# Optimization experiments

Hardware: AMD Instinct MI355X
Metric: run time of the kernel (lower is better)

Reference implementation:

```python
import math
import jax, jax.numpy as jnp
from jax import lax


D_MODEL = 1024
BATCH = 8
SEQ = 8192
DEPTH = 2

GRID_W = 64
CTX_LEN = 256
N_BRANCH = 4
BR_WIDTH = 256
MLA_HEADS = 4
MLA_NOPE = 64
MLA_ROPE = 32
MLA_V = 64
MLA_Q_LORA = 256
MLA_KV_LORA = 128
GMLP_GROUPS = 4
GMLP_CHUNK = 128
DIFF_HEADS = 4
DIFF_D = 32
DN_HEADS = 4
DN_DK = 64
DN_DV = 64
DN_CONV = 3
DN_CHUNK = 64

Q_BLOCK = 128
ROPE_BASE = 10000.0
LN_EPS = 1e-6
DEEPNORM_ALPHA = (2 * DEPTH) ** 0.25
DEEPNORM_BETA = (8 * DEPTH) ** -0.25

MLA_COLS = MLA_Q_LORA + MLA_KV_LORA + MLA_ROPE
GMLP_COLS = 2 * BR_WIDTH
DIFF_COLS = 3 * DIFF_HEADS * 2 * DIFF_D
DN_COLS = 3 * BR_WIDTH + 4 * DN_HEADS
GATE_COLS = N_BRANCH * BR_WIDTH
IN_COLS = MLA_COLS + GMLP_COLS + DIFF_COLS + DN_COLS + GATE_COLS
IN_SPLITS = [MLA_COLS, MLA_COLS + GMLP_COLS, MLA_COLS + GMLP_COLS + DIFF_COLS,
             MLA_COLS + GMLP_COLS + DIFF_COLS + DN_COLS]


def layer_norm(x):
    xf = x.astype(jnp.float32)
    mu = jnp.mean(xf, -1, keepdims=True)
    var = jnp.mean(jnp.square(xf - mu), -1, keepdims=True)
    return ((xf - mu) * lax.rsqrt(var + LN_EPS)).astype(x.dtype)


def rms_norm(x, g):
    xf = x.astype(jnp.float32)
    return (xf * lax.rsqrt(jnp.mean(xf * xf, -1, keepdims=True) + LN_EPS)).astype(x.dtype) * g


def l2_normalize(x):
    xf = x.astype(jnp.float32)
    return (xf * lax.rsqrt(jnp.sum(xf * xf, -1, keepdims=True) + LN_EPS)).astype(x.dtype)


def axial_angles(n, rot_dim):
    rows = n // GRID_W
    row = jnp.repeat(jnp.arange(rows, dtype=jnp.float32), GRID_W)
    col = jnp.tile(jnp.arange(GRID_W, dtype=jnp.float32), rows)
    axis_dim = rot_dim // 2
    inv_freq = ROPE_BASE ** (-jnp.arange(0, axis_dim, 2, dtype=jnp.float32) / axis_dim)
    return row[:, None] * inv_freq, col[:, None] * inv_freq


def rope_1d(x, ang):
    cos = jnp.cos(ang)[None, :, None, :].astype(x.dtype)
    sin = jnp.sin(ang)[None, :, None, :].astype(x.dtype)
    x1, x2 = jnp.split(x, 2, axis=-1)
    return jnp.concatenate([x1 * cos - x2 * sin, x2 * cos + x1 * sin], -1)


def rope_2d(x, angles):
    ang_row, ang_col = angles
    xr, xc = jnp.split(x, 2, axis=-1)
    return jnp.concatenate([rope_1d(xr, ang_row), rope_1d(xc, ang_col)], -1)


def sweep_query_blocks(fn, *qs):
    b, t = qs[0].shape[:2]
    nb = t // Q_BLOCK
    blocks = tuple(jnp.swapaxes(q.reshape(b, nb, Q_BLOCK, *q.shape[2:]), 0, 1) for q in qs)
    out = lax.map(lambda blk: fn(*blk), blocks)
    return jnp.swapaxes(out, 0, 1).reshape(b, t, *out.shape[3:])


def softmax_probs(q, k, scale):
    s = jnp.einsum('bqhd,bkhd->bhqk', q, k).astype(jnp.float32) * scale
    return jax.nn.softmax(s, axis=-1)


def mla_project(p, q_norm, w_uq, kv_norm, w_ukv, angles):
    b, t = p.shape[:2]
    cq, ckv, kr = jnp.split(p, [MLA_Q_LORA, MLA_Q_LORA + MLA_KV_LORA], -1)
    q = (rms_norm(cq, q_norm) @ w_uq).reshape(b, t, MLA_HEADS, MLA_NOPE + MLA_ROPE)
    q_nope, q_rope = jnp.split(q, [MLA_NOPE], -1)
    kv = (rms_norm(ckv, kv_norm) @ w_ukv).reshape(b, t, MLA_HEADS, MLA_NOPE + MLA_V)
    k_nope, v = jnp.split(kv, [MLA_NOPE], -1)
    kr = kr[:, :, None, :]
    if angles is not None:
        q_rope = rope_2d(q_rope, angles)
        kr = rope_2d(kr, angles)
    q = jnp.concatenate([q_nope, q_rope], -1)
    k = jnp.concatenate([k_nope, jnp.broadcast_to(kr, (b, t, MLA_HEADS, MLA_ROPE))], -1)
    return q, k, v


def mla_branch(px, pc, angles, q_norm, w_uq, kv_norm, w_ukv, need_ctx):
    b, t = px.shape[:2]
    qx, kx, vx = mla_project(px, q_norm, w_uq, kv_norm, w_ukv, angles)
    qc, kc, vc = mla_project(pc, q_norm, w_uq, kv_norm, w_ukv, None)
    scale = (MLA_NOPE + MLA_ROPE) ** -0.5

    def attend(k, v):
        def block(qb):
            p = softmax_probs(qb, k, scale).astype(v.dtype)
            return jnp.einsum('bhqk,bkhd->bqhd', p, v)
        return block

    k_all = jnp.concatenate([kx, kc], 1)
    v_all = jnp.concatenate([vx, vc], 1)
    yx = sweep_query_blocks(attend(k_all, v_all), qx).reshape(b, t, BR_WIDTH)
    yc = sweep_query_blocks(attend(kc, vc), qc).reshape(b, pc.shape[1], BR_WIDTH) if need_ctx else None
    return yx, yc


def gmlp_branch(p, ln_g, w_s, b_s):
    b, t = p.shape[:2]
    z = jax.nn.gelu(p)
    u, v = jnp.split(z, 2, -1)
    v = layer_norm(v) * ln_g
    v = v.reshape(b, t // GMLP_CHUNK, GMLP_CHUNK, GMLP_GROUPS, BR_WIDTH // GMLP_GROUPS)
    v = jnp.einsum('gpq,bnqgc->bnpgc', w_s, v) + b_s.T[:, :, None]
    return u * v.reshape(b, t, BR_WIDTH)


def diff_project(p, angles):
    b, t = p.shape[:2]
    q, k, v = jnp.split(p, [2 * DIFF_HEADS * DIFF_D, 4 * DIFF_HEADS * DIFF_D], -1)
    q = q.reshape(b, t, DIFF_HEADS, 2, DIFF_D)
    k = k.reshape(b, t, DIFF_HEADS, 2, DIFF_D)
    q1, q2, k1, k2 = q[..., 0, :], q[..., 1, :], k[..., 0, :], k[..., 1, :]
    if angles is not None:
        q1, q2, k1, k2 = (rope_2d(a, angles) for a in (q1, q2, k1, k2))
    return q1, q2, k1, k2, v.reshape(b, t, DIFF_HEADS, 2 * DIFF_D)


def diff_branch(px, pc, angles, lq1, lk1, lq2, lk2, norm_g, lam_init, need_ctx):
    b, t = px.shape[:2]
    lam = (jnp.exp(jnp.sum((lq1 * lk1).astype(jnp.float32)))
           - jnp.exp(jnp.sum((lq2 * lk2).astype(jnp.float32))) + lam_init)
    scale = DIFF_D ** -0.5
    q1x, q2x, k1x, k2x, vx = diff_project(px, angles)
    q1c, q2c, k1c, k2c, vc = diff_project(pc, None)

    def attend(k1, k2, v):
        def block(q1b, q2b):
            p = softmax_probs(q1b, k1, scale) - lam * softmax_probs(q2b, k2, scale)
            return jnp.einsum('bhqk,bkhd->bqhd', p.astype(v.dtype), v)
        return block

    def finish(o):
        return (rms_norm(o, norm_g) * (1.0 - lam_init)).reshape(o.shape[0], o.shape[1], BR_WIDTH)

    k1_all = jnp.concatenate([k1x, k1c], 1)
    k2_all = jnp.concatenate([k2x, k2c], 1)
    v_all = jnp.concatenate([vx, vc], 1)
    yx = finish(sweep_query_blocks(attend(k1_all, k2_all, v_all), q1x, q2x))
    yc = finish(sweep_query_blocks(attend(k1c, k2c, vc), q1c, q2c)) if need_ctx else None
    return yx, yc


def short_conv(x, w):
    t = x.shape[1]
    pad = DN_CONV // 2
    xp = jnp.pad(x, ((0, 0), (pad, pad), (0, 0)))
    y = xp[:, 0:t] * w[0]
    for i in range(1, DN_CONV):
        y = y + xp[:, i:i + t] * w[i]
    return y


def dn_prep(p, conv_w, a_log, dt_bias):
    b, t = p.shape[:2]
    qkv, a, bb = jnp.split(p, [3 * BR_WIDTH, 3 * BR_WIDTH + 2 * DN_HEADS], -1)
    qkv = jax.nn.silu(short_conv(qkv, conv_w))
    q, k, v = jnp.split(qkv, 3, -1)
    q = l2_normalize(q.reshape(b, t, DN_HEADS, DN_DK)) * (DN_DK ** -0.5)
    k = l2_normalize(k.reshape(b, t, DN_HEADS, DN_DK))
    v = v.reshape(b, t, DN_HEADS, DN_DV)
    a = a.reshape(b, t, 2, DN_HEADS).astype(jnp.float32)
    bb = bb.reshape(b, t, 2, DN_HEADS).astype(jnp.float32)
    g = -jnp.exp(a_log.astype(jnp.float32)) * jax.nn.softplus(a + dt_bias.astype(jnp.float32))
    beta = jax.nn.sigmoid(bb)
    return q, k, v, g, beta


def gated_delta_chunked(q, k, v, g, beta, s0):
    b, t, h, _ = q.shape
    dv = v.shape[-1]
    n = t // DN_CHUNK

    def chunked(a):
        a = a.astype(jnp.float32).reshape(b, n, DN_CHUNK, h, *a.shape[3:])
        return jnp.moveaxis(a, (1, 3), (0, 2))

    qc, kc, vc, gc, bc = chunked(q), chunked(k), chunked(v), chunked(g), chunked(beta)
    gam = jnp.cumsum(gc, -1)
    idx = jnp.arange(DN_CHUNK)
    incl = idx[:, None] >= idx[None, :]
    strict = idx[:, None] > idx[None, :]
    decay = jnp.exp(jnp.where(incl, gam[..., :, None] - gam[..., None, :], -jnp.inf))
    kb = kc * bc[..., None]
    a_mat = jnp.where(strict, jnp.einsum('nbhid,nbhjd->nbhij', kb, kc) * decay, 0.0)
    m = a_mat + jnp.eye(DN_CHUNK, dtype=jnp.float32)
    u = lax.linalg.triangular_solve(m, vc * bc[..., None], left_side=True, lower=True, unit_diagonal=True)
    w = lax.linalg.triangular_solve(m, kb * jnp.exp(gam)[..., None], left_side=True, lower=True,
                                    unit_diagonal=True)
    qk = jnp.where(incl, jnp.einsum('nbhid,nbhjd->nbhij', qc, kc) * decay, 0.0)
    q_dec = qc * jnp.exp(gam)[..., None]
    k_dec = kc * jnp.exp(gam[..., -1:] - gam)[..., None]
    last = jnp.exp(gam[..., -1])

    def step(s, xs):
        u_i, w_i, qk_i, qd_i, kd_i, last_i = xs
        v_new = u_i - jnp.einsum('bhcd,bhde->bhce', w_i, s)
        o_i = jnp.einsum('bhcd,bhde->bhce', qd_i, s) + jnp.einsum('bhij,bhje->bhie', qk_i, v_new)
        s = s * last_i[..., None, None] + jnp.einsum('bhcd,bhce->bhde', kd_i, v_new)
        return s, o_i

    s, o = lax.scan(step, s0.astype(jnp.float32), (u, w, qk, q_dec, k_dec, last))
    o = jnp.moveaxis(o, (0, 2), (1, 3)).reshape(b, t, h, dv)
    return o, s


def run_direction(q, k, v, g, beta, s0, d):
    if d == 0:
        return gated_delta_chunked(q, k, v, g[:, :, 0], beta[:, :, 0], s0)
    fl = lambda a: jnp.flip(a, 1)
    o, s = gated_delta_chunked(fl(q), fl(k), fl(v), fl(g[:, :, 1]), fl(beta[:, :, 1]), s0)
    return fl(o), s


def deltanet_branch(px, pc, conv_w, a_log, dt_bias, norm_g, need_ctx):
    b, t = px.shape[:2]
    qx, kx, vx, gx, bx = dn_prep(px, conv_w, a_log, dt_bias)
    qc, kc, vc, gcx, bcx = dn_prep(pc, conv_w, a_log, dt_bias)
    s0 = jnp.zeros((b, DN_HEADS, DN_DK, DN_DV), jnp.float32)
    oc_f, sc_f = run_direction(qc, kc, vc, gcx, bcx, s0, 0)
    oc_b, sc_b = run_direction(qc, kc, vc, gcx, bcx, s0, 1)
    ox_f, _ = run_direction(qx, kx, vx, gx, bx, sc_f, 0)
    ox_b, _ = run_direction(qx, kx, vx, gx, bx, sc_b, 1)

    def finish(o):
        return rms_norm(o.astype(px.dtype), norm_g).reshape(o.shape[0], o.shape[1], BR_WIDTH)

# ... rest of the reference not shown
```

## Files before the change

### kernel.hip

```cpp
#include <hip/hip_runtime.h>
#include <hip/hip_cooperative_groups.h>
#include <cstdio>
#include <cstdint>
namespace cg = cooperative_groups;
#ifndef EXP_ATTN2
#define EXP_ATTN2 0
#endif
#ifndef EXP_SCAN2
#define EXP_SCAN2 0
#endif
#ifndef EXP_DNL2
#define EXP_DNL2 0
#endif
#ifndef EXP_SYNC
#define EXP_SYNC 0
#endif
#ifndef EXP_WIN2
#define EXP_WIN2 0
#endif
#ifndef EXP_ROWS2
#define EXP_ROWS2 0
#endif
#ifndef EXP_GATE2
#define EXP_GATE2 0
// ... 736 lines not shown
        asm volatile("s_waitcnt lgkmcnt(0)" ::: "memory"); __builtin_amdgcn_s_barrier(); asm volatile("" ::: "memory");
        if (wid >= 4) {
            if (step + 2 < 132) { SCAN_ISSUE(step + 2); asm volatile("s_waitcnt vmcnt(10)" ::: "memory"); }
            else asm volatile("s_waitcnt vmcnt(0)" ::: "memory");
        } else {
            const int ch = scan_chunk(step, bl, d);
            const float last = last_n; if (step + 1 < 132) last_n = LAST[(d * NCH + scan_chunk(step + 1, bl, d)) * 4 + h];
            const LAS unsigned char* sb = lds + (step % 3) * STG;
#define SCAN_A(arr_, mt_, s_) (*(const LAS bf16x8*)(sb + (arr_) * 8192 + (16 * (mt_) + fr) * 128 + (((4 * (s_) + fg) ^ (fr & 7)) << 4)))
            bf16x8 Sb[2]; Sb[0] = pack_b(S[0], S[1]); Sb[1] = pack_b(S[2], S[3]);
            f32x4 vn[4];
#pragma unroll
            for (int mt = 0; mt < 4; ++mt) { f32x4 a = (f32x4){0.f, 0.f, 0.f, 0.f};
#pragma unroll
                for (int s = 0; s < 2; ++s) a = __builtin_amdgcn_mfma_f32_16x16x32_bf16(SCAN_A(0, mt, s), Sb[s], a, 0, 0, 0);
                const int ur = 16 * sl + fr; const u32x2 uw = *(const LAS u32x2*)(sb + 8192 + ur * 128 + (((2 * mt + (fg >> 1)) ^ (ur & 7)) << 4) + 8 * (fg & 1));
                vn[mt][0] = lo2f(uw.x) - a[0]; vn[mt][1] = hi2f(uw.x) - a[1]; vn[mt][2] = lo2f(uw.y) - a[2]; vn[mt][3] = hi2f(uw.y) - a[3]; }
            bf16x8 vb[2]; vb[0] = pack_b(vn[0], vn[1]); vb[1] = pack_b(vn[2], vn[3]);
#pragma unroll
            for (int mt = 0; mt < 4; ++mt) { f32x4 o = (f32x4){0.f, 0.f, 0.f, 0.f};
#pragma unroll
                for (int s = 0; s < 2; ++s) { o = __builtin_amdgcn_mfma_f32_16x16x32_bf16(SCAN_A(3, mt, s), Sb[s], o, 0, 0, 0); o = __builtin_amdgcn_mfma_f32_16x16x32_bf16(SCAN_A(2, mt, s), vb[s], o, 0, 0, 0); }
#pragma unroll
                for (int rg = 0; rg < 4; ++rg) { const int c = 16 * mt + 4 * fg + rg; const size_t row = (size_t)(ch * 64 + (d ? 63 - c : c));
                    O[row * 256 + h * 64 + 16 * sl + fr] = f2bf(o[rg]); } }
#pragma unroll
            for (int mt = 0; mt < 4; ++mt) { f32x4 a = S[mt] * last;
#pragma unroll
                for (int s = 0; s < 2; ++s) a = __builtin_amdgcn_mfma_f32_16x16x32_bf16(SCAN_A(4, mt, s), vb[s], a, 0, 0, 0);
                S[mt] = a; }
#undef SCAN_A
        }
    }
#undef SCAN_ISSUE
    asm volatile("s_waitcnt vmcnt(0) lgkmcnt(0)" ::: "memory");
}

typedef short v4i16_t __attribute__((ext_vector_type(4)));
__device__ __forceinline__ s16x4 tr_read(const LAS bf16_t* p) { return __builtin_bit_cast(s16x4, __builtin_amdgcn_ds_read_tr16_b64_v4i16((LAS v4i16_t*)p)); }

template <bool DIFF>
__device__ __forceinline__ void attn_pass(const LAS Params& P, LAS unsigned char* lds, int bl, int head, int map, int r0, bool isctx, int tq0, f32x16 (&O)[2]) {
    constexpr int DQK = DIFF ? 32 : 96, NKS = DQK / 16, KP = DQK + 8, VP = 72;
    constexpr int KBUF = 64 * KP * 2, VBUF = 64 * VP * 2, BUF = KBUF + VBUF;
    const int tid = otid(), lane = tid & 63, wid = tid >> 6, r32 = lane & 31, hh = lane >> 5;
    const float scale = (DIFF ? 0.17677669529663687f : 0.10206207261596575f) * LOG2E;
    const GAS bf16_t* PC = (const GAS bf16_t*)(P.ws + WS_PC); const GAS bf16_t* Qm = (const GAS bf16_t*)(P.ws + WS_Q); const GAS bf16_t* KV = (const GAS bf16_t*)(P.ws + WS_KV); const GAS bf16_t* KR = (const GAS bf16_t*)(P.ws + WS_KR);
    const GAS float* RC_ = (const GAS float*)(P.ws + WS_ROPE); const GAS float* RS_ = RC_ + SEQ * 16;
    bf16x8 qf[NKS];
    { const int qrow = r0 + 32 * wid + r32; const int tq = tq0 + 32 * wid + r32;
      const GAS bf16_t* qp = DIFF ? PC + (size_t)qrow * 768 + (head * 2 + map) * 32 : Qm + (size_t)qrow * 512 + head * 96;
#pragma unroll
      for (int ks = 0; ks < NKS; ++ks) { const u32x4 w = *(const GAS u32x4*)(qp + 16 * ks + 8 * hh);
          float v[8] = {lo2f(w.x), hi2f(w.x), lo2f(w.y), hi2f(w.y), lo2f(w.z), hi2f(w.z), lo2f(w.w), hi2f(w.w)};
          if (ks >= NKS - 2) { const int half = ks - (NKS - 2);
#pragma unroll
              for (int j = 0; j < 8; ++j) { const float ot = shx(v[j], lane, 32);
                  if (!isctx) { const float cs = RC_[tq * 16 + half * 8 + j], sn = RS_[tq * 16 + half * 8 + j]; v[j] = hh ? v[j] * cs + ot * sn : v[j] * cs - ot * sn; } } }
          union { u32x4 u; bf16x8 b; } t; t.u.x = pk2(v[0] * scale, v[1] * scale); t.u.y = pk2(v[2] * scale, v[3] * scale); t.u.z = pk2(v[4] * scale, v[5] * scale); t.u.w = pk2(v[6] * scale, v[7] * scale);
          qf[ks] = t.b; } }
    O[0] = (f32x16)(0.f); O[1] = (f32x16)(0.f);
    float mrun = 0.f, lrun = 0.f;
    bf16x8 kone = (bf16x8)(0), qneg = (bf16x8)(0); if (hh == 0) kone[0] = (short)0x3f80;
    const int kt0 = isctx ? 128 : 0, kt1 = 132;
    u32x4 kregA[2], vregA, kregB[2], vregB;
    const GAS unsigned char* gbase = DIFF ? (const GAS unsigned char*)PC : (const GAS unsigned char*)KV;
    unsigned ok0, ok1, ov, ik0, ik1, iv; int lk0, lk1, lv;
    const int ka0 = DIFF ? ((tid & 255) >> 2) : (tid / 12), kc0 = DIFF ? (tid & 3) : (tid % 12), ka1 = ((tid & 255) + 512) / 12, kc1 = ((tid & 255) + 512) % 12, va = tid >> 3, vc = tid & 7;
    const bool has0 = DIFF ? (tid < 256) : true, has1 = DIFF ? false : (tid + 512 < 768);
    constexpr unsigned KR_REL = (unsigned)(WS_KR - WS_KV);
#define ATT_REBASE(kt_) do { const unsigned rb_ = (kt_) < 128 ? (unsigned)(bl * SEQ + (kt_) * 64) : (unsigned)(RX + bl * CL + ((kt_) - 128) * 64); \
        if constexpr (DIFF) { ok0 = ((rb_ + ka0) * 768 + 256 + (head * 2 + map) * 32 + 8 * kc0) * 2; ik0 = 64 * 768 * 2; ok1 = ok0; ik1 = 0; ov = ((rb_ + va) * 768 + 512 + head * 64 + 8 * vc) * 2; iv = 64 * 768 * 2; } \
        else { if (kc0 < 8) { ok0 = ((rb_ + ka0) * 512 + head * 128 + 8 * kc0) * 2; ik0 = 64 * 512 * 2; } else { ok0 = KR_REL + ((rb_ + ka0) * 32 + 8 * (kc0 - 8)) * 2; ik0 = 64 * 32 * 2; } \
               if (kc1 < 8) { ok1 = ((rb_ + ka1) * 512 + head * 128 + 8 * kc1) * 2; ik1 = 64 * 512 * 2; } else { ok1 = KR_REL + ((rb_ + ka1) * 32 + 8 * (kc1 - 8)) * 2; ik1 = 64 * 32 * 2; } \
               ov = ((rb_ + va) * 512 + head * 128 + 64 + 8 * vc) * 2; iv = 64 * 512 * 2; } } while (0)
#define ATT_GLOAD(kt_, kreg, vreg) do { if ((kt_) == 128) ATT_REBASE(128); \
        kreg[0] = *(const GAS u32x4*)(gbase + ok0); if constexpr (!DIFF) kreg[1] = *(const GAS u32x4*)(gbase + ok1); vreg = *(const GAS u32x4*)(gbase + ov); if ((kt_) + 1 < kt1) { ok0 += ik0; ok1 += ik1; ov += iv; } } while (0)
#define ATT_LSTORE(buf_, kreg, vreg) do { LAS bf16_t* b_ = (LAS bf16_t*)(lds + (buf_) * BUF); \
        if (has0) *(LAS u32x4*)(b_ + lk0) = kreg[0]; if (has1) *(LAS u32x4*)(b_ + lk1) = kreg[1]; *(LAS u32x4*)(b_ + lv) = vreg; } while (0)
    lk0 = ka0 * KP + 8 * kc0; lk1 = ka1 * KP + 8 * kc1; lv = KBUF / 2 + va * VP + 8 * vc;
    ATT_REBASE(kt0);
    ATT_GLOAD(kt0, kregA, vregA); ATT_GLOAD(kt0 + 1, kregB, vregB);
    f32x16 st[2]; s16x4 vfr[2][2][2][2];
#define ATT_X(buf) do { \
        const LAS bf16_t* Kb = (const LAS bf16_t*)(lds + buf * BUF); const LAS bf16_t* Vb = (const LAS bf16_t*)(lds + buf * BUF + KBUF); \
        _Pragma("unroll") \
        for (int j2 = 0; j2 < 2; ++j2) { bf16x8 kfr[NKS]; \
            _Pragma("unroll") for (int ks = 0; ks < NKS; ++ks) kfr[ks] = *(const LAS bf16x8*)(Kb + (32 * j2 + r32) * KP + 16 * ks + 8 * hh); \
            _Pragma("unroll") for (int ks = 0; ks < NKS; ++ks) asm volatile("" : "+v"(kfr[ks])); \
            st[j2] = (f32x16)(0.f); \
            _Pragma("unroll") for (int ks = 0; ks < NKS; ++ks) st[j2] = __builtin_amdgcn_mfma_f32_32x32x16_bf16(kfr[ks], qf[ks], st[j2], 0, 0, 0); \
            st[j2] = __builtin_amdgcn_mfma_f32_32x32x16_bf16(kone, qneg, st[j2], 0, 0, 0); } \
        _Pragma("unroll") \
        for (int j2 = 0; j2 < 2; ++j2) \
        _Pragma("unroll") \
            for (int s = 0; s < 2; ++s) { const int kb = 32 * j2 + 16 * s + 4 * hh + ((lane & 15) >> 2); \
        _Pragma("unroll") \
                for (int dt = 0; dt < 2; ++dt) { const int dcol = 32 * dt + 16 * ((lane >> 4) & 1) + 4 * (lane & 3); \
                    vfr[j2][s][dt][0] = tr_read(Vb + kb * VP + dcol); vfr[j2][s][dt][1] = tr_read(Vb + (kb + 8) * VP + dcol); } } \
    } while (0)
#define ATT_Y(kt) do { \
        float mx = fmaxf(st[0][0], st[1][0]); \
        _Pragma("unroll") \
        for (int i = 1; i < 16; ++i) { mx = fmaxf(mx, st[0][i]); mx = fmaxf(mx, st[1][i]); } \
        { auto r_ = __builtin_amdgcn_permlane32_swap(__float_as_uint(mx), __float_as_uint(mx), false, false); mx = fmaxf(__uint_as_float(r_[0]), __uint_as_float(r_[1])); }                                              \
        const bool first = kt == kt0; \
        if (first || __builtin_amdgcn_ballot_w64(mx > 8.0f) != 0ull) {              \
            const float want = mrun + (first ? mx : fmaxf(mx, 0.f)); const float mnew = bf2f(f2bf(want)); const float up = mnew - mrun, alpha = __builtin_amdgcn_exp2f(-up); \
            mrun = mnew; lrun *= alpha; O[0] *= alpha; O[1] *= alpha; st[0] -= up; st[1] -= up; if (hh == 0) qneg[0] = (short)f2bf(-mnew); \
        } \
        float ps0 = 0.f, ps1 = 0.f, ps2 = 0.f, ps3 = 0.f; \
        _Pragma("unroll") \
        for (int j2 = 0; j2 < 2; ++j2) \
        _Pragma("unroll") \
            for (int i = 0; i < 16; i += 4) { const float p0 = __builtin_amdgcn_exp2f(st[j2][i]), p1 = __builtin_amdgcn_exp2f(st[j2][i + 1]), p2 = __builtin_amdgcn_exp2f(st[j2][i + 2]), p3 = __builtin_amdgcn_exp2f(st[j2][i + 3]); \
                st[j2][i] = p0; st[j2][i + 1] = p1; st[j2][i + 2] = p2; st[j2][i + 3] = p3; ps0 += p0; ps1 += p1; ps2 += p2; ps3 += p3; } \
        lrun += (ps0 + ps1) + (ps2 + ps3); \
        _Pragma("unroll") \
        for (int j2 = 0; j2 < 2; ++j2) \
        _Pragma("unroll") \
            for (int s = 0; s < 2; ++s) { union { u32x4 u; bf16x8 b; } pf; \
                pf.u.x = cvt_pk_bf16(st[j2][8 * s], st[j2][8 * s + 1]); pf.u.y = cvt_pk_bf16(st[j2][8 * s + 2], st[j2][8 * s + 3]); pf.u.z = cvt_pk_bf16(st[j2][8 * s + 4], st[j2][8 * s + 5]); pf.u.w = cvt_pk_bf16(st[j2][8 * s + 6], st[j2][8 * s + 7]); \
        _Pragma("unroll") \
                for (int dt = 0; dt < 2; ++dt) { const s16x4 a0 = vfr[j2][s][dt][0], a1 = vfr[j2][s][dt][1]; \
                    bf16x8 af; af[0] = a0[0]; af[1] = a0[1]; af[2] = a0[2]; af[3] = a0[3]; af[4] = a1[0]; af[5] = a1[1]; af[6] = a1[2]; af[7] = a1[3]; \
                    O[dt] = __builtin_amdgcn_mfma_f32_32x32x16_bf16(af, pf.b, O[dt], 0, 0, 0); } } \
    } while (0)
    ATT_LSTORE(0, kregA, vregA); ATT_GLOAD(kt0 + 2, kregA, vregA);
    if (__builtin_amdgcn_readfirstlane(wid >> 2) == 0) {
        __syncthreads(); ATT_X(0); __syncthreads(); ATT_Y(kt0);
        for (int kt2 = kt0 + 1; kt2 + 1 < kt1; kt2 += 2) {
            ATT_LSTORE(1, kregB, vregB); ATT_GLOAD(kt2 + 2, kregB, vregB); __syncthreads(); ATT_X(1); __syncthreads(); ATT_Y(kt2);
            ATT_LSTORE(0, kregA, vregA); ATT_GLOAD(kt2 + 3, kregA, vregA); __syncthreads(); ATT_X(0); __syncthreads(); ATT_Y(kt2 + 1); }
        ATT_LSTORE(1, kregB, vregB); ATT_GLOAD(kt1 + 1, kregB, vregB); __syncthreads(); ATT_X(1); __syncthreads(); ATT_Y(kt1 - 1);
        __syncthreads();
    } else {
        __syncthreads();
        for (int kt2 = kt0; kt2 + 2 < kt1; kt2 += 2) {
            __syncthreads(); ATT_X(0); ATT_LSTORE(1, kregB, vregB); ATT_GLOAD(kt2 + 3, kregB, vregB); __syncthreads(); ATT_Y(kt2);
            __syncthreads(); ATT_X(1); ATT_LSTORE(0, kregA, vregA); ATT_GLOAD(kt2 + 4, kregA, vregA); __syncthreads(); ATT_Y(kt2 + 1); }
        __syncthreads(); ATT_X(0); ATT_LSTORE(1, kregB, vregB); ATT_GLOAD(kt1 + 1, kregB, vregB); __syncthreads(); ATT_Y(kt1 - 2);
        __syncthreads(); ATT_X(1); __syncthreads(); ATT_Y(kt1 - 1);
    }
#undef ATT_X
#undef ATT_Y
    const float lt = lrun + shx(lrun, lane, 32); const float inv = 1.0f / lt;
    O[0] *= inv; O[1] *= inv;
    __syncthreads();
#undef ATT_REBASE
#undef ATT_GLOAD
#undef ATT_LSTORE
}

__device__ __forceinline__ void attn_unit(const LAS Params& P, LAS unsigned char* lds, int l, int hf, int kind, int bl, int head, int qb, bool isctx) {
    const int r0 = isctx ? RX + bl * CL : bl * SEQ + qb * 256; const int tq0 = qb * 256;
#define ATT_EPI_COORDS asm volatile("" ::: "memory"); const int lane = otid() & 63, wid = otid() >> 6, r32 = lane & 31, hh = lane >> 5; const GAS bf16_t* PG = (const GAS bf16_t*)(P.ws + WS_PG); const size_t row = (size_t)(r0 + 32 * wid + r32);
    if (kind == 0) {
        f32x16 O[2]; attn_pass<false>(P, lds, bl, head, 0, r0, isctx, tq0, O);
        ATT_EPI_COORDS
        GAS bf16_t* Y0 = (GAS bf16_t*)(P.ws + WS_Y);
#pragma unroll
        for (int dt = 0; dt < 2; ++dt)
#pragma unroll
            for (int rg = 0; rg < 4; ++rg) { const int d0 = 32 * dt + 8 * rg + 4 * hh; const u32x2 gw = *(const GAS u32x2*)(PG + row * 1024 + head * 64 + d0);
                u32x2 o; o.x = pk2(O[dt][4 * rg] * siluf(lo2f(gw.x)), O[dt][4 * rg + 1] * siluf(hi2f(gw.x))); o.y = pk2(O[dt][4 * rg + 2] * siluf(lo2f(gw.y)), O[dt][4 * rg + 3] * siluf(hi2f(gw.y)));
                *(GAS u32x2*)(Y0 + row * 256 + head * 64 + d0) = o; }
    } else {
        f32x16 O1[2], O2[2];
        int lq = l; asm volatile("" : "+s"(lq));
        const float lam_init = 0.8f - 0.6f * __expf(-0.3f * (float)lq);
        attn_pass<true>(P, lds, bl, head, 0, r0, isctx, tq0, O1);
        attn_pass<true>(P, lds, bl, head, 1, r0, isctx, tq0, O2);
        ATT_EPI_COORDS
        float d1 = 0.f, d2 = 0.f; if (lane < 32) { d1 = P.in[I_LQ1][l * 32 + lane] * P.in[I_LK1][l * 32 + lane]; d2 = P.in[I_LQ2][l * 32 + lane] * P.in[I_LK2][l * 32 + lane]; }
        const float lam = __expf(wsum(d1, lane)) - __expf(wsum(d2, lane)) + lam_init;
        float ss = 0.f;
#pragma unroll
        for (int dt = 0; dt < 2; ++dt)
#pragma unroll
            for (int i = 0; i < 16; ++i) { const float o = O1[dt][i] - lam * O2[dt][i]; O1[dt][i] = o; ss += o * o; }
        ss += shx(ss, lane, 32);
        const float rs = rsqrtf(ss * (1.0f / 64.0f) + LN_EPS) * (1.0f - lam_init);
        GAS bf16_t* Y2 = (GAS bf16_t*)(P.ws + WS_Y) + (size_t)2 * RH * 256;
#pragma unroll
        for (int dt = 0; dt < 2; ++dt)
#pragma unroll
            for (int rg = 0; rg < 4; ++rg) { const int d0 = 32 * dt + 8 * rg + 4 * hh; const u32x2 gw = *(const GAS u32x2*)(PG + row * 1024 + 512 + head * 64 + d0);
                const f32x4 ng = *(const GAS f32x4*)(P.in[I_DNORM] + l * 64 + d0);
                u32x2 o; o.x = pk2(O1[dt][4 * rg] * rs * ng[0] * siluf(lo2f(gw.x)), O1[dt][4 * rg + 1] * rs * ng[1] * siluf(hi2f(gw.x)));
                o.y = pk2(O1[dt][4 * rg + 2] * rs * ng[2] * siluf(lo2f(gw.y)), O1[dt][4 * rg + 3] * rs * ng[3] * siluf(hi2f(gw.y)));
                *(GAS u32x2*)(Y2 + row * 256 + head * 64 + d0) = o; }
    }
}

#undef ATT_EPI_COORDS
__device__ __forceinline__ void phase_attn(const LAS Params& P, LAS unsigned char* lds, int l, int hf, bool need_ctx, int ctr_off, bool do_scan = true) {
    if (do_scan && obid() < 32) dn_scan_wg(P, lds, obid());
#if EXP_SCAN2
    if (obid() < 32) { __syncthreads(); dn_scan_wg(P, lds, obid()); }
#endif
    const int q0 = obid() & 7;
    const int nper = 128 + (need_ctx ? 4 : 0);
    LAS int* su = (LAS int*)(lds + LDS_BYTES - 64);
    for (int dq = 0; dq < 8; ++dq) { const int q = (q0 + dq) & 7;
        for (;;) {
            __syncthreads();
            if (otid() == 0) { const unsigned long long cb = (unsigned long long)(GAS unsigned*)(P.ws + WS_CTR); const unsigned lo_ = __builtin_amdgcn_readfirstlane((unsigned)cb), hi_ = __builtin_amdgcn_readfirstlane((unsigned)(cb >> 32));
                unsigned* cp = (unsigned*)(((unsigned long long)hi_ << 32) | lo_) + ctr_off + q * 16; su[0] = (int)atomicAdd(cp, 1u); }
            __syncthreads();
            const int v = su[0];
            if (v >= nper) break;
            if (v < 128) { const int g = q + 8 * (v >> 5), kind = g < 16 ? 1 : 0, w = g & 15; attn_unit(P, lds, l, hf, kind, w >> 2, w & 3, v & 31, false); }
            else { const int g = q + 8 * (v - 128), kind = g < 16 ? 1 : 0, w = g & 15; attn_unit(P, lds, l, hf, kind, w >> 2, w & 3, 0, true); }
        } }
}

__device__ __forceinline__ void phase_dn_finish(const LAS Params& P, int l, int nrows) {
    const int lane = otid() & 63, gw = obid() * 8 + (otid() >> 6), gs = ogrid() * 8;
    const GAS bf16_t* OF = (const GAS bf16_t*)(P.ws + WS_OF); const GAS bf16_t* OB = (const GAS bf16_t*)(P.ws + WS_OB); const GAS bf16_t* PG = (const GAS bf16_t*)(P.ws + WS_PG);
    GAS bf16_t* Y3 = (GAS bf16_t*)(P.ws + WS_Y) + (size_t)3 * RH * 256;
    if (gw >= nrows) return;
    u32x2 a = *(const GAS u32x2*)(OF + (size_t)gw * 256 + 4 * lane), b = *(const GAS u32x2*)(OB + (size_t)gw * 256 + 4 * lane), gw4 = *(const GAS u32x2*)(PG + (size_t)gw * 1024 + 768 + 4 * lane);
    const f32x4 ng = *(const GAS f32x4*)(P.in[I_DNNORM] + l * 64 + ((4 * lane) & 63));
    for (int r = gw; r < nrows; r += gs) {
        const int rn = r + gs < nrows ? r + gs : r;
        const u32x2 an = *(const GAS u32x2*)(OF + (size_t)rn * 256 + 4 * lane), bn = *(const GAS u32x2*)(OB + (size_t)rn * 256 + 4 * lane), gn = *(const GAS u32x2*)(PG + (size_t)rn * 1024 + 768 + 4 * lane);
        float o[4] = {lo2f(a.x) + lo2f(b.x), hi2f(a.x) + hi2f(b.x), lo2f(a.y) + lo2f(b.y), hi2f(a.y) + hi2f(b.y)};
        const float rs = rsqrtf(gsum16(o[0] * o[0] + o[1] * o[1] + o[2] * o[2] + o[3] * o[3], lane) * (1.0f / 64.0f) + LN_EPS);
        u32x2 w; w.x = pk2(o[0] * rs * ng[0] * siluf(lo2f(gw4.x)), o[1] * rs * ng[1] * siluf(hi2f(gw4.x))); w.y = pk2(o[2] * rs * ng[2] * siluf(lo2f(gw4.y)), o[3] * rs * ng[3] * siluf(hi2f(gw4.y)));
        *(GAS u32x2*)(Y3 + (size_t)r * 256 + 4 * lane) = w;
        a = an; b = bn; gw4 = gn;
    }
}

__device__ __forceinline__ void phase_ln_out(const LAS Params& P, int l, int hf, int nrows) {
    const int lane = otid() & 63, gw = obid() * 8 + (otid() >> 6), gs = ogrid() * 8;
    if (gw >= nrows) return;
    f32x4 v[4], vn[4];
    { const RowInfo ri = row_info(hf, gw); const GAS float* xr = row_dst(P, ri);
#pragma unroll
      for (int i = 0; i < 4; ++i) v[i] = *(const GAS f32x4*)(xr + 256 * i + 4 * lane); }
    for (int r = gw; r < nrows; r += gs) {
        const RowInfo ri = row_info(hf, r); GAS float* xr = row_dst(P, ri);
        { const int rn = r + gs < nrows ? r + gs : r; const RowInfo rin = row_info(hf, rn); const GAS float* xn = row_dst(P, rin);
#pragma unroll
          for (int i = 0; i < 4; ++i) vn[i] = *(const GAS f32x4*)(xn + 256 * i + 4 * lane); }
        float s = 0.f;
#pragma unroll
        for (int i = 0; i < 4; ++i) s += (v[i][0] + v[i][1]) + (v[i][2] + v[i][3]);
        const float mu = wsum(s, lane) * (1.0f / 1024.0f); float q = 0.f;
#pragma unroll
        for (int i = 0; i < 4; ++i) { const f32x4 d = v[i] - mu; q += (d[0] * d[0] + d[1] * d[1]) + (d[2] * d[2] + d[3] * d[3]); }
        const float rstd = rsqrtf(wsum(q, lane) * (1.0f / 1024.0f) + LN_EPS);
#pragma unroll
        for (int i = 0; i < 4; ++i) { const int cb = 256 * i + 4 * lane; const f32x4 g = *(const GAS f32x4*)(P.in[I_LNG] + l * DM + cb), bb = *(const GAS f32x4*)(P.in[I_LNB] + l * DM + cb);
            *(GAS f32x4*)(xr + cb) = (v[i] - mu) * rstd * g + bb; }
#pragma unroll
        for (int i = 0; i < 4; ++i) v[i] = vn[i];
    }
}

__device__ __forceinline__ void phase_ln_h(const LAS Params& P, int l, int hf) {
    const int lane = otid() & 63, gw = obid() * 8 + (otid() >> 6), gs = ogrid() * 8;
    GAS bf16_t* H = (GAS bf16_t*)(P.ws + WS_H);
    if (gw >= RH) return;
    f32x4 v[4], vn[4];
    { const RowInfo ri = row_info(hf, gw); const GAS float* xr = row_dst(P, ri);
#pragma unroll
      for (int i = 0; i < 4; ++i) v[i] = *(const GAS f32x4*)(xr + 256 * i + 4 * lane); }
    for (int r = gw; r < RH; r += gs) {
        const RowInfo ri = row_info(hf, r); GAS float* xr = row_dst(P, ri);
        { const int rn = r + gs < RH ? r + gs : r; const RowInfo rin = row_info(hf, rn); const GAS float* xn = row_dst(P, rin);
#pragma unroll
          for (int i = 0; i < 4; ++i) vn[i] = *(const GAS f32x4*)(xn + 256 * i + 4 * lane); }
        float s = 0.f;
#pragma unroll
        for (int i = 0; i < 4; ++i) s += (v[i][0] + v[i][1]) + (v[i][2] + v[i][3]);
        float mu = wsum(s, lane) * (1.0f / 1024.0f), q = 0.f;
#pragma unroll
        for (int i = 0; i < 4; ++i) { const f32x4 d = v[i] - mu; q += (d[0] * d[0] + d[1] * d[1]) + (d[2] * d[2] + d[3] * d[3]); }
        float rstd = rsqrtf(wsum(q, lane) * (1.0f / 1024.0f) + LN_EPS);
        s = 0.f;
#pragma unroll
        for (int i = 0; i < 4; ++i) { const int cb = 256 * i + 4 * lane; const f32x4 g = *(const GAS f32x4*)(P.in[I_LNG] + l * DM + cb), bb = *(const GAS f32x4*)(P.in[I_LNB] + l * DM + cb);
            v[i] = (v[i] - mu) * rstd * g + bb; *(GAS f32x4*)(xr + cb) = v[i]; s += (v[i][0] + v[i][1]) + (v[i][2] + v[i][3]); }
        mu = wsum(s, lane) * (1.0f / 1024.0f); q = 0.f;
#pragma unroll
        for (int i = 0; i < 4; ++i) { const f32x4 d = v[i] - mu; q += (d[0] * d[0] + d[1] * d[1]) + (d[2] * d[2] + d[3] * d[3]); }
        rstd = rsqrtf(wsum(q, lane) * (1.0f / 1024.0f) + LN_EPS);
        const GAS float* md = (const GAS float*)(P.ws + WS_MOD) + ((size_t)(l + 1) * 9 + (ri.isctx ? 8 : ri.b)) * 3072;
#pragma unroll
        for (int i = 0; i < 4; ++i) { const int cb = 256 * i + 4 * lane;
            const f32x4 sh = *(const GAS f32x4*)(md + cb), scv = *(const GAS f32x4*)(md + 1024 + cb);
            const f32x4 h = (v[i] - mu) * rstd * (scv + 1.0f) + sh;
            u32x2 w; w.x = pk2(h[0], h[1]); w.y = pk2(h[2], h[3]);
            *(GAS u32x2*)(H + (size_t)r * DM + cb) = w; }
#pragma unroll
        for (int i = 0; i < 4; ++i) v[i] = vn[i];
    }
}

#define XB_TMO      128
#define XB_XCNT(j)  (256  + 64 * (j))
#define XB_XSUB(j)  (1280 + 64 * (j))
#define XB_XGEN(j)  (2304 + 64 * (j))
#define XB_TOP      3328
#define XB_TOPGEN   3392
#define XCD_BAR_WORDS 3456
#define XB_SPIN_CAP (1u << 18)

__device__ __forceinline__ unsigned xb_ld(unsigned* p)              { return __hip_atomic_load(p, __ATOMIC_RELAXED, __HIP_MEMORY_SCOPE_AGENT); }
__device__ __forceinline__ unsigned xb_add(unsigned* p, unsigned v) { return __hip_atomic_fetch_add(p, v, __ATOMIC_RELAXED, __HIP_MEMORY_SCOPE_AGENT); }
__device__ __forceinline__ unsigned xb_xcc_id() { return (unsigned)__builtin_amdgcn_s_getreg((3 << 11) | 20) & 0xFu; }
#define XB_SPIN(cond, bar) do { unsigned _sp = 0; while (cond) { __builtin_amdgcn_s_sleep(1); \
    if ((++_sp & 255u) == 0u) { if (xb_ld(&(bar)[XB_TMO])) break; if (_sp > XB_SPIN_CAP) { atomicAdd(&(bar)[XB_TMO], 1u); break; } } } } while (0)

struct XcdBarrier {
    unsigned* bar; unsigned x;
    volatile LAS unsigned* st;
};

__device__ __forceinline__ XcdBarrier xcd_barrier_post(unsigned* bar, volatile LAS unsigned* st) {
    XcdBarrier b; b.bar = bar; b.x = xb_xcc_id(); b.st = st;
    if (threadIdx.x == 0) (void)xb_add(&bar[XB_XCNT(b.x)], 1u);
    return b;
// ... 151 lines not shown
```

Measured before the change: 9.961 ms.

## Fuse both differential-attention passes into one pass sharing K/V tile loads

Replaces the two sequential attn_pass calls for the differential attention branch with a single pass that streams each K/V tile once and computes both softmax maps (q1/k1 and q2/k2 halves) against it. The shared V fragments are read once per tile and feed both output accumulators. This is meant to halve global and LDS traffic for K/V and the number of barriers in that branch. In exchange the kernel holds two sets of accumulators and running stats, which raises register pressure and may lower occupancy.

```diff
diff --git a/kernel.hip b/kernel.hip
--- a/kernel.hip
+++ b/kernel.hip
@@ -912,6 +912,80 @@
 #undef ATT_LSTORE
 }
 
+__device__ __forceinline__ void attn_pass_diff2(const LAS Params& P, LAS unsigned char* lds, int bl, int head, int r0, bool isctx, int tq0, f32x16 (&O1)[2], f32x16 (&O2)[2]) {
+    constexpr int KP = 72, VP = 72, KBUF = 64 * KP * 2, VBUF = 64 * VP * 2, BUF = KBUF + VBUF;
+    const int tid = otid(), lane = tid & 63, wid = tid >> 6, r32 = lane & 31, hh = lane >> 5;
+    const float scale = 0.17677669529663687f * LOG2E;
+    const GAS bf16_t* PC = (const GAS bf16_t*)(P.ws + WS_PC);
+    const GAS float* RC_ = (const GAS float*)(P.ws + WS_ROPE); const GAS float* RS_ = RC_ + SEQ * 16;
+    bf16x8 qf[2][2];
+    { const int qrow = r0 + 32 * wid + r32; const int tq = tq0 + 32 * wid + r32;
+#pragma unroll
+      for (int mp = 0; mp < 2; ++mp) { const GAS bf16_t* qp = PC + (size_t)qrow * 768 + (head * 2 + mp) * 32;
+#pragma unroll
+          for (int ks = 0; ks < 2; ++ks) { const u32x4 w = *(const GAS u32x4*)(qp + 16 * ks + 8 * hh);
+              float v[8] = {lo2f(w.x), hi2f(w.x), lo2f(w.y), hi2f(w.y), lo2f(w.z), hi2f(w.z), lo2f(w.w), hi2f(w.w)};
+#pragma unroll
+              for (int j = 0; j < 8; ++j) { const float ot = shx(v[j], lane, 32);
+                  if (!isctx) { const float cs = RC_[tq * 16 + ks * 8 + j], sn = RS_[tq * 16 + ks * 8 + j]; v[j] = hh ? v[j] * cs + ot * sn : v[j] * cs - ot * sn; } }
+              union { u32x4 u; bf16x8 b; } t; t.u.x = pk2(v[0] * scale, v[1] * scale); t.u.y = pk2(v[2] * scale, v[3] * scale); t.u.z = pk2(v[4] * scale, v[5] * scale); t.u.w = pk2(v[6] * scale, v[7] * scale);
+              qf[mp][ks] = t.b; } } }
+    O1[0] = (f32x16)(0.f); O1[1] = (f32x16)(0.f); O2[0] = (f32x16)(0.f); O2[1] = (f32x16)(0.f);
+    float mrun1 = 0.f, lrun1 = 0.f, mrun2 = 0.f, lrun2 = 0.f;
+    bf16x8 kone = (bf16x8)(0), qneg1 = (bf16x8)(0), qneg2 = (bf16x8)(0); if (hh == 0) kone[0] = (short)0x3f80;
+    const int kt0 = isctx ? 128 : 0, kt1 = 132;
+    u32x4 kregA, vregA, kregB, vregB;
+    const GAS unsigned char* gbase = (const GAS unsigned char*)PC;
+    unsigned ok, ov; const unsigned inc = 64 * 768 * 2; const int ka = tid >> 3, kc = tid & 7;
+    const int lk = ka * KP + 8 * kc, lv = KBUF / 2 + ka * VP + 8 * kc;
+#define D2_REBASE(kt_) do { const unsigned rb_ = (kt_) < 128 ? (unsigned)(bl * SEQ + (kt_) * 64) : (unsigned)(RX + bl * CL + ((kt_) - 128) * 64); \
+        ok = ((rb_ + ka) * 768 + 256 + head * 64 + 8 * kc) * 2; ov = ((rb_ + ka) * 768 + 512 + head * 64 + 8 * kc) * 2; } while (0)
+#define D2_GLOAD(kt_, kreg, vreg) do { if ((kt_) == 128) D2_REBASE(128); kreg = *(const GAS u32x4*)(gbase + ok); vreg = *(const GAS u32x4*)(gbase + ov); if ((kt_) + 1 < kt1) { ok += inc; ov += inc; } } while (0)
+#define D2_LSTORE(buf_, kreg, vreg) do { LAS bf16_t* b_ = (LAS bf16_t*)(lds + (buf_) * BUF); *(LAS u32x4*)(b_ + lk) = kreg; *(LAS u32x4*)(b_ + lv) = vreg; } while (0)
+#define D2_MAP(kt, buf, mp, mrun, lrun, qneg, O) do { \
+        const LAS bf16_t* Kb = (const LAS bf16_t*)(lds + (buf) * BUF); f32x16 st[2]; bf16x8 kfr[2][2]; \
+        _Pragma("unroll") for (int j2 = 0; j2 < 2; ++j2) _Pragma("unroll") for (int ks = 0; ks < 2; ++ks) kfr[j2][ks] = *(const LAS bf16x8*)(Kb + (32 * j2 + r32) * KP + 32 * (mp) + 16 * ks + 8 * hh); \
+        _Pragma("unroll") for (int j2 = 0; j2 < 2; ++j2) { st[j2] = (f32x16)(0.f); \
+            _Pragma("unroll") for (int ks = 0; ks < 2; ++ks) st[j2] = __builtin_amdgcn_mfma_f32_32x32x16_bf16(kfr[j2][ks], qf[mp][ks], st[j2], 0, 0, 0); \
+            st[j2] = __builtin_amdgcn_mfma_f32_32x32x16_bf16(kone, qneg, st[j2], 0, 0, 0); } \
+        float mx = fmaxf(st[0][0], st[1][0]); \
+        _Pragma("unroll") for (int i = 1; i < 16; ++i) { mx = fmaxf(mx, st[0][i]); mx = fmaxf(mx, st[1][i]); } \
+        { auto r_ = __builtin_amdgcn_permlane32_swap(__float_as_uint(mx), __float_as_uint(mx), false, false); mx = fmaxf(__uint_as_float(r_[0]), __uint_as_float(r_[1])); } \
+        const bool first = (kt) == kt0; \
+        if (first || __builtin_amdgcn_ballot_w64(mx > 8.0f) != 0ull) { \
+            const float want = mrun + (first ? mx : fmaxf(mx, 0.f)); const float mnew = bf2f(f2bf(want)); const float up = mnew - mrun, alpha = __builtin_amdgcn_exp2f(-up); \
+            mrun = mnew; lrun *= alpha; O[0] *= alpha; O[1] *= alpha; st[0] -= up; st[1] -= up; if (hh == 0) qneg[0] = (short)f2bf(-mnew); } \
+        float ps0 = 0.f, ps1 = 0.f, ps2 = 0.f, ps3 = 0.f; \
+        _Pragma("unroll") for (int j2 = 0; j2 < 2; ++j2) _Pragma("unroll") for (int i = 0; i < 16; i += 4) { \
+            const float p0 = __builtin_amdgcn_exp2f(st[j2][i]), p1 = __builtin_amdgcn_exp2f(st[j2][i + 1]), p2 = __builtin_amdgcn_exp2f(st[j2][i + 2]), p3 = __builtin_amdgcn_exp2f(st[j2][i + 3]); \
+            st[j2][i] = p0; st[j2][i + 1] = p1; st[j2][i + 2] = p2; st[j2][i + 3] = p3; ps0 += p0; ps1 += p1; ps2 += p2; ps3 += p3; } \
+        lrun += (ps0 + ps1) + (ps2 + ps3); \
+        _Pragma("unroll") for (int j2 = 0; j2 < 2; ++j2) _Pragma("unroll") for (int s = 0; s < 2; ++s) { union { u32x4 u; bf16x8 b; } pf; \
+            pf.u.x = cvt_pk_bf16(st[j2][8 * s], st[j2][8 * s + 1]); pf.u.y = cvt_pk_bf16(st[j2][8 * s + 2], st[j2][8 * s + 3]); pf.u.z = cvt_pk_bf16(st[j2][8 * s + 4], st[j2][8 * s + 5]); pf.u.w = cvt_pk_bf16(st[j2][8 * s + 6], st[j2][8 * s + 7]); \
+            _Pragma("unroll") for (int dt = 0; dt < 2; ++dt) { const s16x4 a0 = vfr[j2][s][dt][0], a1 = vfr[j2][s][dt][1]; \
+                bf16x8 af; af[0] = a0[0]; af[1] = a0[1]; af[2] = a0[2]; af[3] = a0[3]; af[4] = a1[0]; af[5] = a1[1]; af[6] = a1[2]; af[7] = a1[3]; \
+                O[dt] = __builtin_amdgcn_mfma_f32_32x32x16_bf16(af, pf.b, O[dt], 0, 0, 0); } } } while (0)
+#define D2_BODY(kt, buf, kreg, vreg) do { \
+        D2_LSTORE(buf, kreg, vreg); __syncthreads(); D2_GLOAD((kt) + 2, kreg, vreg); \
+        const LAS bf16_t* Vb = (const LAS bf16_t*)(lds + (buf) * BUF + KBUF); s16x4 vfr[2][2][2][2]; \
+        _Pragma("unroll") for (int j2 = 0; j2 < 2; ++j2) _Pragma("unroll") for (int s = 0; s < 2; ++s) { const int kb = 32 * j2 + 16 * s + 4 * hh + ((lane & 15) >> 2); \
+            _Pragma("unroll") for (int dt = 0; dt < 2; ++dt) { const int dcol = 32 * dt + 16 * ((lane >> 4) & 1) + 4 * (lane & 3); \
+                vfr[j2][s][dt][0] = tr_read(Vb + kb * VP + dcol); vfr[j2][s][dt][1] = tr_read(Vb + (kb + 8) * VP + dcol); } } \
+        D2_MAP(kt, buf, 0, mrun1, lrun1, qneg1, O1); \
+        D2_MAP(kt, buf, 1, mrun2, lrun2, qneg2, O2); } while (0)
+    D2_REBASE(kt0);
+    D2_GLOAD(kt0, kregA, vregA); D2_GLOAD(kt0 + 1, kregB, vregB);
+    for (int kt2 = kt0; kt2 < kt1; kt2 += 2) { D2_BODY(kt2, 0, kregA, vregA); D2_BODY(kt2 + 1, 1, kregB, vregB); }
+    { const float lt = lrun1 + shx(lrun1, lane, 32); const float inv = 1.0f / lt; O1[0] *= inv; O1[1] *= inv; }
+    { const float lt = lrun2 + shx(lrun2, lane, 32); const float inv = 1.0f / lt; O2[0] *= inv; O2[1] *= inv; }
+    __syncthreads();
+#undef D2_REBASE
+#undef D2_GLOAD
+#undef D2_LSTORE
+#undef D2_MAP
+#undef D2_BODY
+}
+
 __device__ __forceinline__ void attn_unit(const LAS Params& P, LAS unsigned char* lds, int l, int hf, int kind, int bl, int head, int qb, bool isctx) {
     const int r0 = isctx ? RX + bl * CL : bl * SEQ + qb * 256; const int tq0 = qb * 256;
 #define ATT_EPI_COORDS asm volatile("" ::: "memory"); const int lane = otid() & 63, wid = otid() >> 6, r32 = lane & 31, hh = lane >> 5; const GAS bf16_t* PG = (const GAS bf16_t*)(P.ws + WS_PG); const size_t row = (size_t)(r0 + 32 * wid + r32);
@@ -929,8 +1003,7 @@
         f32x16 O1[2], O2[2];
         int lq = l; asm volatile("" : "+s"(lq));
         const float lam_init = 0.8f - 0.6f * __expf(-0.3f * (float)lq);
-        attn_pass<true>(P, lds, bl, head, 0, r0, isctx, tq0, O1);
-        attn_pass<true>(P, lds, bl, head, 1, r0, isctx, tq0, O2);
+        attn_pass_diff2(P, lds, bl, head, r0, isctx, tq0, O1, O2);
         ATT_EPI_COORDS
         float d1 = 0.f, d2 = 0.f; if (lane < 32) { d1 = P.in[I_LQ1][l * 32 + lane] * P.in[I_LK1][l * 32 + lane]; d2 = P.in[I_LQ2][l * 32 + lane] * P.in[I_LK2][l * 32 + lane]; }
         const float lam = __expf(wsum(d1, lane)) - __expf(wsum(d2, lane)) + lam_init;
```

New measurement: 9.880 ms. No clear change (-0.8%).
